# Kernel optimization log

Measured on AMD Instinct MI355X. Metric: run time of the kernel, lower is better.

Reference implementation:

```python
"""Hybrid YOCO-style autoregressive decoder trunk (DEPTH layers, all mixers causal).

Layers 0 .. DEPTH//2-1 (mixer A): gated short convolution y = W_out(B * conv3(C * (W_in x))).
Layers DEPTH//2 .. DEPTH-1 (mixer B): native sparse attention with compressed-block,
selected-block (top-n, gathered) and sliding-window branches, merged by sigmoid gates.
All key/value-side quantities of mixer B (three K/V pairs, compressed block keys/values)
are computed ONCE from the residual stream after the last mixer-A layer and shared by
every mixer-B layer; each B layer owns its query / gate projection and output projection.
Every layer: half-step SwiGLU FFN, token mixer, half-step SwiGLU FFN (macaron); every
sub-layer is wrapped in sandwich RMSNorm and adaLN shift/scale/gate from c.
Positions: ALiBi linear penalties (no rotation) in all attention branches.

Inputs: x (BATCH, SEQ, D_MODEL), c (BATCH, D_MODEL), weights from setup_inputs().
Output: (BATCH, SEQ, D_MODEL).
"""
import jax
import jax.numpy as jnp
from jax import lax

D_MODEL = 1024
BATCH = 8
SEQ = 4096
DEPTH = 4

N_HEADS = 16
HEAD_DIM = D_MODEL // N_HEADS
N_KV_GROUPS = 4
HEADS_PER_GROUP = N_HEADS // N_KV_GROUPS
N_BRANCH = 3
CMP_LEN = 32
CMP_STRIDE = 16
CMP_HIDDEN = 4 * HEAD_DIM
SLC_LEN = 64
SLC_TOP_N = 16
WINDOW = 512
Q_BLOCK = 64
D_FF = 2816
CONV_WIDTH = 3
RMS_EPS = 1e-6
NEG_INF = -1e30
FORCE_SCORE = 1e30


def rms_norm(x, g):
    x32 = x.astype(jnp.float32)
    y = x32 * lax.rsqrt(jnp.mean(x32 * x32, axis=-1, keepdims=True) + RMS_EPS)
    return (y * g.astype(jnp.float32)).astype(x.dtype)


def masked_softmax(s, mask):
    s = jnp.where(mask, s, NEG_INF)
    m = jnp.max(s, axis=-1, keepdims=True)
    e = jnp.where(mask, jnp.exp(s - m), 0.0)
    return e / jnp.maximum(jnp.sum(e, axis=-1, keepdims=True), 1e-30)


def alibi_slopes():
    h = jnp.arange(1, N_HEADS + 1, dtype=jnp.float32)
    return jnp.exp2(-8.0 * h / N_HEADS).reshape(N_KV_GROUPS, HEADS_PER_GROUP)


def modulate_pre(x, g_pre, shift, scale):
    return rms_norm(x, g_pre) * (1.0 + scale[:, None, :]) + shift[:, None, :]


def gated_post_add(x, y, g_post, gate, weight):
    return x + weight * gate[:, None, :] * rms_norm(y, g_post)


def swiglu_ffn(h, w_in, w_out):
    g, u = jnp.split(h @ w_in, 2, axis=-1)
    return (jax.nn.silu(g) * u) @ w_out


def causal_shift(v, n):
    if n == 0:
        return v
    return jnp.pad(v[:, :-n], ((0, 0), (n, 0), (0, 0)))


def short_conv_mixer(h, w_in, conv_w, w_out):
    b_gate, c_gate, u = jnp.split(h @ w_in, 3, axis=-1)
    v = c_gate * u
    y = sum(conv_w[k] * causal_shift(v, CONV_WIDTH - 1 - k) for k in range(CONV_WIDTH))
    return (b_gate * y) @ w_out


def build_shared_kv(x, c, kv_norm_g, kv_ada_w, kv_ada_b, kv_w, cmp_pos, cmp_w1, cmp_w2):
    '''K/V side of every NSA branch, computed once from the residual stream x.'''
    B, S, _ = x.shape
    G, dh = N_KV_GROUPS, HEAD_DIM
    shift, scale = jnp.split(jax.nn.silu(c) @ kv_ada_w + kv_ada_b, 2, axis=-1)
    h = modulate_pre(x, kv_norm_g, shift, scale)
    kv = (h @ kv_w).reshape(B, S, N_BRANCH, 2, G, dh)
    kv = jnp.transpose(kv, (2, 3, 0, 4, 1, 5))
    n_cmp = (S - CMP_LEN) // CMP_STRIDE + 1
    tok = jnp.arange(n_cmp)[:, None] * CMP_STRIDE + jnp.arange(CMP_LEN)[None, :]
    blocks = kv[0][:, :, :, tok] + cmp_pos[:, None, None, None]
    blocks = blocks.reshape(2, B, G, n_cmp, CMP_LEN * dh)
    hid = jax.nn.gelu(jnp.einsum('kbgnf,kfh->kbgnh', blocks, cmp_w1))
    kv_cmp = jnp.einsum('kbgnh,khd->kbgnd', hid, cmp_w2)
    kv_slc = kv[1].reshape(2, B, G, S // SLC_LEN, SLC_LEN, dh)
    kv_win = jnp.pad(kv[2], ((0, 0), (0, 0), (0, 0), (WINDOW, 0), (0, 0)))
    return kv_cmp, kv_slc, kv_win


def nsa_mixer(h, kv_cmp, kv_slc, kv_win, w_in, w_out):
    B, S, _ = h.shape
    G, R, dh = N_KV_GROUPS, HEADS_PER_GROUP, HEAD_DIM
    f32 = jnp.float32
    proj = h @ w_in
    q = proj[..., :N_HEADS * dh].reshape(B, S, G, R, dh) * (dh ** -0.5)
    gates = jax.nn.sigmoid(proj[..., N_HEADS * dh:].astype(f32)).reshape(B, S, N_BRANCH, G, R)
    k_cmp, v_cmp = kv_cmp[0], kv_cmp[1]
    k_slc, v_slc = kv_slc[0], kv_slc[1]
    k_win, v_win = kv_win[0], kv_win[1]
    n_cmp = k_cmp.shape[2]
    n_slc = k_slc.shape[2]
    top_n = min(SLC_TOP_N, n_slc)
    cmp_start = jnp.arange(n_cmp) * CMP_STRIDE
    cmp_end = cmp_start + CMP_LEN - 1
    slc_start = jnp.arange(n_slc) * SLC_LEN
    overlap = ((cmp_start[:, None] < slc_start[None, :] + SLC_LEN)
               & (cmp_end[:, None] >= slc_start[None, :])).astype(f32)
    slopes = alibi_slopes()
    sl5 = slopes[None, :, :, None, None]
    bi = jnp.arange(B)[:, None, None, None]
    gi = jnp.arange(G)[None, :, None, None]
    blk = jnp.arange(n_slc)

    def attend_block(qi):
        q0 = qi * Q_BLOCK
        qb = lax.dynamic_slice_in_dim(q, q0, Q_BLOCK, axis=1)
        t = q0 + jnp.arange(Q_BLOCK)
        d_cmp = t[:, None] - cmp_end[None, :]
        s = jnp.einsum('bqgrd,bgnd->bgrqn', qb, k_cmp, preferred_element_type=f32)
        s = s - sl5 * d_cmp.astype(f32)
        p_cmp = masked_softmax(s, d_cmp >= 0)
        o_cmp = jnp.einsum('bgrqn,bgnd->bqgrd', p_cmp.astype(v_cmp.dtype), v_cmp)
        imp = jnp.einsum('bgrqn,nj->bgqj', p_cmp, overlap)
        cur = t // SLC_LEN
        forced = (blk[None, :] == 0) | (blk[None, :] == cur[:, None]) | (blk[None, :] == cur[:, None] - 1)
        future = slc_start[None, :] > t[:, None]
        imp = jnp.where(forced, FORCE_SCORE, jnp.where(future, NEG_INF, imp))
        _, idx = lax.top_k(imp, top_n)
        k_sel = k_slc[bi, gi, idx]
        v_sel = v_slc[bi, gi, idx]
        d_sel = t[None, None, :, None, None] - (idx[..., None] * SLC_LEN + jnp.arange(SLC_LEN))
        s = jnp.einsum('bqgrd,bgqnld->bgrqnl', qb, k_sel, preferred_element_type=f32)
        s = s - slopes[None, :, :, None, None, None] * d_sel[:, :, None].astype(f32)
        s = s.reshape(B, G, R, Q_BLOCK, top_n * SLC_LEN)
        m_sel = (d_sel >= 0)[:, :, None].reshape(B, G, 1, Q_BLOCK, top_n * SLC_LEN)
        p_sel = masked_softmax(s, m_sel).reshape(B, G, R, Q_BLOCK, top_n, SLC_LEN)
        o_sel = jnp.einsum('bgrqnl,bgqnld->bqgrd', p_sel.astype(v_sel.dtype), v_sel)
        kw = lax.dynamic_slice_in_dim(k_win, q0, WINDOW + Q_BLOCK, axis=2)
        vw = lax.dynamic_slice_in_dim(v_win, q0, WINDOW + Q_BLOCK, axis=2)
        spos = q0 - WINDOW + jnp.arange(WINDOW + Q_BLOCK)
        d_win = t[:, None] - spos[None, :]
        m_win = (d_win >= 0) & (d_win < WINDOW) & (spos[None, :] >= 0)
        s = jnp.einsum('bqgrd,bgkd->bgrqk', qb, kw, preferred_element_type=f32)
        s = s - sl5 * d_win.astype(f32)
        p_win = masked_softmax(s, m_win)
        o_win = jnp.einsum('bgrqk,bgkd->bqgrd', p_win.astype(vw.dtype), vw)
        g = lax.dynamic_slice_in_dim(gates, q0, Q_BLOCK, axis=1)
        o = (g[:, :, 0, :, :, None] * o_cmp.astype(f32)
             + g[:, :, 1, :, :, None] * o_sel.astype(f32)
             + g[:, :, 2, :, :, None] * o_win.astype(f32))
        return o.astype(h.dtype)

    o = lax.map(attend_block, jnp.arange(S // Q_BLOCK))
    o = jnp.moveaxis(o, 0, 1).reshape(B, S, N_HEADS * dh)
    return o @ w_out


def setup_inputs(seed: int = 0) -> dict:
    key = jax.random.key(seed)
    ks = jax.random.split(key, 20)
    f32 = jnp.float32
    D = D_MODEL
    n_a = DEPTH // 2
    n_b = DEPTH - n_a
    kv_cols = N_BRANCH * 2 * N_KV_GROUPS * HEAD_DIM

    def dense(k, shape, fan_in):
        return jax.random.normal(k, shape, f32) * fan_in ** -0.5

    def small(k, shape, s):
        return jax.random.normal(k, shape, f32) * s

    return {
        "x": jax.random.normal(ks[0], (BATCH, SEQ, D), f32),
        "c": jax.random.normal(ks[1], (BATCH, D), f32),
        "ada_w": dense(ks[2], (DEPTH, D, 9 * D), D),
        "ada_b": small(ks[3], (DEPTH, 9 * D), 0.01),
        "norm_g": 1.0 + small(ks[4], (DEPTH, 3, 2, D), 0.05),
        "ffn_w_in": dense(ks[5], (DEPTH, 2, D, 2 * D_FF), D),
        "ffn_w_out": dense(ks[6], (DEPTH, 2, D_FF, D), D_FF),
        "a_w_in": dense(ks[7], (n_a, D, 3 * D), D),
        "a_conv": dense(ks[8], (n_a, CONV_WIDTH, D), CONV_WIDTH),
        "a_w_out": dense(ks[9], (n_a, D, D), D),
        "kv_norm_g": 1.0 + small(ks[10], (D,), 0.05),
        "kv_ada_w": dense(ks[11], (D, 2 * D), D),
        "kv_ada_b": small(ks[12], (2 * D,), 0.01),
        "kv_w": dense(ks[13], (D, kv_cols), D),
        "cmp_pos": small(ks[14], (2, CMP_LEN, HEAD_DIM), 0.1),
        "cmp_w1": dense(ks[15], (2, CMP_LEN * HEAD_DIM, CMP_HIDDEN), CMP_LEN * HEAD_DIM),
        "cmp_w2": dense(ks[16], (2, CMP_HIDDEN, HEAD_DIM), CMP_HIDDEN),
        "b_w_in": dense(ks[17], (n_b, D, N_HEADS * HEAD_DIM + N_BRANCH * N_HEADS), D),
        "b_w_out": dense(ks[18], (n_b, N_HEADS * HEAD_DIM, D), N_HEADS * HEAD_DIM),
    }


def reference(x, c, ada_w, ada_b, norm_g, ffn_w_in, ffn_w_out, a_w_in, a_conv, a_w_out,
              kv_norm_g, kv_ada_w, kv_ada_b, kv_w, cmp_pos, cmp_w1, cmp_w2, b_w_in, b_w_out):
    B = x.shape[0]
    D = x.shape[-1]
    n_a = DEPTH // 2
    kv_cmp = kv_slc = kv_win = None
    for layer in range(DEPTH):
        if layer == n_a:
            kv_cmp, kv_slc, kv_win = build_shared_kv(
                x, c, kv_norm_g, kv_ada_w, kv_ada_b, kv_w, cmp_pos, cmp_w1, cmp_w2)
        mod = (jax.nn.silu(c) @ ada_w[layer] + ada_b[layer]).reshape(B, 3, 3, D)
        g = norm_g[layer]
        h = modulate_pre(x, g[0, 0], mod[:, 0, 0], mod[:, 0, 1])
        y = swiglu_ffn(h, ffn_w_in[layer, 0], ffn_w_out[layer, 0])
        x = gated_post_add(x, y, g[0, 1], mod[:, 0, 2], 0.5)
        h = modulate_pre(x, g[1, 0], mod[:, 1, 0], mod[:, 1, 1])
        if layer < n_a:
            y = short_conv_mixer(h, a_w_in[layer], a_conv[layer], a_w_out[layer])
        else:
            y = nsa_mixer(h, kv_cmp, kv_slc, kv_win, b_w_in[layer - n_a], b_w_out[layer - n_a])
        x = gated_post_add(x, y, g[1, 1], mod[:, 1, 2], 1.0)
        h = modulate_pre(x, g[2, 0], mod[:, 2, 0], mod[:, 2, 1])
        y = swiglu_ffn(h, ffn_w_in[layer, 1], ffn_w_out[layer, 1])
        x = gated_post_add(x, y, g[2, 1], mod[:, 2, 2], 0.5)
    return x
```

## Files before the change

### kernel.hip

```cpp
#include <hip/hip_runtime.h>
#include <hip/hip_cooperative_groups.h>
#include <cstdio>
#include <cstdint>
namespace cg = cooperative_groups;
namespace pg8 {
#define PG8_LAS __attribute__((address_space(3)))
typedef unsigned short bf16_t;
typedef short bf16x8 __attribute__((ext_vector_type(8)));
typedef float f32x4 __attribute__((ext_vector_type(4)));
typedef unsigned u32x4 __attribute__((ext_vector_type(4)));
constexpr int BM = 256, BK = 64, HALF = 128, HTB = HALF * BK * 2  , STAGE_BYTES = 8 * HTB, NXCD = 8, WGM = 8;

__host__ __device__ __forceinline__ int lds_byte(int r, int c) { const int st = (r >> 4) * 2 + (c >> 5), rr = r & 15, cc = c & 31, ob = rr * 64 + cc * 2; return st * 1024 + (ob ^ (((ob >> 9) & 1) << 5)); }
__host__ __device__ __forceinline__ void stage_rc(int b, int& R, int& C) { const int st = b / 1024, sb = b % 1024, swz = sb ^ (((sb >> 9) & 1) << 5); R = (st >> 1) * 16 + swz / 64; C = (st & 1) * 32 + (swz % 64) / 2; }
__host__ __device__ __forceinline__ int perm32(int rho) { const int n = rho >> 4, i = rho & 15; return 8 * (i >> 2) + 4 * n + (i & 3); }

struct Unit { int pm, pn; };
struct Gemm { const bf16_t* A; const bf16_t* Bt; int M, N, K, lda; };

struct StaticOrder {
    int nM, nN, nwg, G, c;
    __host__ __device__ void init(int M, int N, int G_, int c_) { nM = M / BM; nN = N / BM; nwg = nM * nN; G = G_; c = c_; }
    __host__ __device__ bool next(int i, Unit& u) const {
        const long L = (long)i * G + c; if (L >= nwg) return false;
// ... 21 lines not shown
template <class Epi, class Sched, bool ALIGN_EPI = false, bool SP2 = false>
__device__ __forceinline__ void gemm_phase(PG8_LAS unsigned char* lds, const Gemm g, const Sched& S, const Epi& E, const int tid) {
    const int wid = __builtin_amdgcn_readfirstlane(tid >> 6), lane = tid & 63, wr = wid >> 2, wc = wid & 3, fr = lane & 15, fq = lane >> 4;
    const int K = g.K, nt = K / BK;
    unsigned voffA[2], voffB[2];
#pragma unroll
    for (int i = 0; i < 2; ++i) { int R, C; stage_rc(tid * 16 + i * 8192, R, C); const int Rb = Epi::PERM ? ((R & ~31) + perm32(R & 31)) : R;
        voffA[i] = (unsigned)(R * g.lda + C) * 2u; voffB[i] = (unsigned)(Rb * K + C) * 2u; }
    const size_t kstep = (size_t)(BK * 2);
    const size_t hstepB = (size_t)HALF * K * 2, hstepA = (size_t)HALF * g.lda * 2;
    const size_t tstepB = 2 * hstepB, tstepA = 2 * hstepA;
    const unsigned ldsw = (unsigned)wid * 1024u;
    const int aoff = lds_byte(wr * 64 + fr, fq * 8), boff = lds_byte(wc * 32 + fr, fq * 8);
#define PG8_SA(b, h) (((b) * 2 + (h)) * HTB)
#define PG8_SB(b, h) ((4 + (b) * 2 + (h)) * HTB)
#define PG8_STAGE(bufoff, gbase, voff) do { _Pragma("unroll") for (int _i = 0; _i < 2; ++_i) \
        __builtin_amdgcn_global_load_lds((const unsigned*)((const char*)(gbase) + (voff)[_i]), (PG8_LAS unsigned*)(lds + (bufoff) + ldsw + _i * 8192), 16, 0, 0); } while (0)
#define PG8_LDA(dst, b, h) do { _Pragma("unroll") for (int m = 0; m < 4; ++m) _Pragma("unroll") for (int k = 0; k < 2; ++k) dst[m][k] = *(const PG8_LAS bf16x8*)(lds + PG8_SA(b, h) + aoff + m * 2048 + k * 1024); } while (0)
#define PG8_LDB(dst, b, h) do { _Pragma("unroll") for (int n = 0; n < 2; ++n) _Pragma("unroll") for (int k = 0; k < 2; ++k) dst[n][k] = *(const PG8_LAS bf16x8*)(lds + PG8_SB(b, h) + boff + n * 2048 + k * 1024); } while (0)
#define PG8_MMA(ai, bj, At, Bt) do { __builtin_amdgcn_s_setprio(1); _Pragma("unroll") for (int m = 0; m < 4; ++m) _Pragma("unroll") for (int n = 0; n < 2; ++n) _Pragma("unroll") for (int k = 0; k < 2; ++k) \
        acc[ai][bj][m][n] = __builtin_amdgcn_mfma_f32_16x16x32_bf16(Bt[n][k], At[m][k], acc[ai][bj][m][n], 0, 0, 0); __builtin_amdgcn_s_setprio(0); } while (0)
#define PG8_WAIT_V(n) asm volatile("s_waitcnt vmcnt(" #n ")" ::: "memory")
#define PG8_WAIT_L(n) asm volatile("s_waitcnt lgkmcnt(" #n ")" ::: "memory")
#define PG8_BAR __builtin_amdgcn_s_barrier()
#define PG8_SCHED __builtin_amdgcn_sched_barrier(0)
    Unit cur, nxt; int ui = 0;
    if (!S.next(0, cur)) return;
    f32x4 acc[2][2][4][2];
#pragma unroll
    for (int a = 0; a < 2; ++a)
#pragma unroll
        for (int b = 0; b < 2; ++b)
#pragma unroll
            for (int m = 0; m < 4; ++m)
#pragma unroll
                for (int n = 0; n < 2; ++n) acc[a][b][m][n] = (f32x4){0.f, 0.f, 0.f, 0.f};
    bf16x8 At[4][2], B0[2][2], B1[2][2];
    const char* cA = (const char*)g.A + (size_t)cur.pm * tstepA; const char* cB = (const char*)g.Bt + (size_t)cur.pn * tstepB;
    S.a_ready(cur);
    if constexpr (SP2) {
        PG8_STAGE(PG8_SB(0, 0), cB, voffB); PG8_STAGE(PG8_SB(0, 1), cB + hstepB, voffB); PG8_STAGE(PG8_SA(0, 0), cA, voffA); PG8_STAGE(PG8_SA(0, 1), cA + hstepA, voffA);
        if (wr == 1) PG8_BAR;
        PG8_WAIT_V(2); PG8_BAR;
        PG8_STAGE(PG8_SB(1, 0), cB + kstep, voffB); PG8_STAGE(PG8_SA(1, 0), cA + kstep, voffA); PG8_STAGE(PG8_SB(1, 1), cB + hstepB + kstep, voffB);
        PG8_WAIT_V(6); PG8_BAR;
    } else {
        PG8_STAGE(PG8_SB(0, 0), cB, voffB); PG8_STAGE(PG8_SA(0, 0), cA, voffA); PG8_STAGE(PG8_SB(0, 1), cB + hstepB, voffB); PG8_STAGE(PG8_SA(0, 1), cA + hstepA, voffA);
        if (wr == 1) PG8_BAR;
        PG8_WAIT_V(4); PG8_BAR;
        PG8_STAGE(PG8_SB(1, 0), cB + kstep, voffB); PG8_STAGE(PG8_SA(1, 0), cA + kstep, voffA); PG8_STAGE(PG8_SB(1, 1), cB + hstepB + kstep, voffB);
        PG8_WAIT_V(6); PG8_BAR;
    }
    for (;;) {
        const bool has_next = S.next(ui + 1, nxt);
        const char* nA = has_next ? (const char*)g.A + (size_t)nxt.pm * tstepA : cA; const char* nB = has_next ? (const char*)g.Bt + (size_t)nxt.pn * tstepB : cB;
        for (int t = 0; t < nt; t += 2) {
            const bool last = (t == nt - 2);
            const char* a1 = cA + (size_t)(t + 1) * kstep;
            const char* a2 = last ? nA : cA + (size_t)(t + 2) * kstep; const char* b2 = last ? nB : cB + (size_t)(t + 2) * kstep;
            const char* a3 = a2 + kstep; const char* b3 = b2 + kstep;
            if (last && has_next) S.a_ready(nxt);
            if constexpr (SP2) {
            PG8_LDB(B0, 0, 0); PG8_LDB(B1, 0, 1); PG8_SCHED; PG8_LDA(At, 0, 0); PG8_STAGE(PG8_SA(1, 1), a1 + hstepA, voffA);
            PG8_WAIT_V(8); PG8_WAIT_L(0); PG8_BAR; PG8_MMA(0, 0, At, B0); PG8_MMA(0, 1, At, B1); PG8_BAR; PG8_SCHED;
            PG8_LDA(At, 0, 1); PG8_STAGE(PG8_SB(0, 0), b2, voffB); PG8_STAGE(PG8_SB(0, 1), b2 + hstepB, voffB); PG8_STAGE(PG8_SA(0, 0), a2, voffA);
            PG8_WAIT_V(8); PG8_WAIT_L(0); PG8_BAR; PG8_MMA(1, 0, At, B0); PG8_MMA(1, 1, At, B1); PG8_BAR; PG8_SCHED;
            PG8_LDB(B0, 1, 0); PG8_LDB(B1, 1, 1); PG8_SCHED; PG8_LDA(At, 1, 0); PG8_STAGE(PG8_SA(0, 1), a2 + hstepA, voffA);
            PG8_WAIT_V(8); PG8_WAIT_L(0); PG8_BAR; PG8_MMA(0, 0, At, B0); PG8_MMA(0, 1, At, B1); PG8_BAR; PG8_SCHED;
            PG8_LDA(At, 1, 1); PG8_STAGE(PG8_SB(1, 0), b3, voffB); PG8_STAGE(PG8_SB(1, 1), b3 + hstepB, voffB); PG8_STAGE(PG8_SA(1, 0), a3, voffA);
            PG8_WAIT_V(8); PG8_WAIT_L(0); PG8_BAR; PG8_MMA(1, 0, At, B0); PG8_MMA(1, 1, At, B1); PG8_BAR; PG8_SCHED;
            } else {
            PG8_LDB(B0, 0, 0); PG8_SCHED; PG8_LDA(At, 0, 0); PG8_STAGE(PG8_SA(1, 1), a1 + hstepA, voffA);
            PG8_WAIT_L(8); PG8_BAR; PG8_WAIT_L(0); PG8_MMA(0, 0, At, B0); PG8_BAR; PG8_SCHED;
            PG8_LDB(B1, 0, 1); PG8_STAGE(PG8_SB(0, 0), b2, voffB);
            PG8_BAR; PG8_WAIT_L(0); PG8_MMA(0, 1, At, B1); PG8_BAR;
            PG8_LDA(At, 0, 1); PG8_STAGE(PG8_SA(0, 0), a2, voffA);
            PG8_BAR; PG8_WAIT_L(0); PG8_MMA(1, 0, At, B0); PG8_BAR; PG8_SCHED;
            PG8_STAGE(PG8_SB(0, 1), b2 + hstepB, voffB);
            PG8_WAIT_V(6); PG8_BAR; PG8_MMA(1, 1, At, B1); PG8_BAR;
            PG8_LDB(B0, 1, 0); PG8_SCHED; PG8_LDA(At, 1, 0); PG8_STAGE(PG8_SA(0, 1), a2 + hstepA, voffA);
            PG8_WAIT_L(8); PG8_BAR; PG8_WAIT_L(0); PG8_MMA(0, 0, At, B0); PG8_BAR; PG8_SCHED;
            PG8_LDB(B1, 1, 1); PG8_STAGE(PG8_SB(1, 0), b3, voffB);
            PG8_BAR; PG8_WAIT_L(0); PG8_MMA(0, 1, At, B1); PG8_BAR;
            PG8_LDA(At, 1, 1); PG8_STAGE(PG8_SA(1, 0), a3, voffA);
            PG8_BAR; PG8_WAIT_L(0); PG8_MMA(1, 0, At, B0); PG8_BAR; PG8_SCHED;
            PG8_STAGE(PG8_SB(1, 1), b3 + hstepB, voffB);
            PG8_WAIT_V(6); PG8_BAR; PG8_MMA(1, 1, At, B1); PG8_BAR;
            }
        }
        if constexpr (ALIGN_EPI) { if (wr == 0) PG8_BAR; }
        if constexpr (!Epi::AFTER_DRAIN) { E(acc, cur, wr, wc, fr, fq); S.done(cur); }
        if (!has_next) break;
#pragma unroll
        for (int a = 0; a < 2; ++a)
#pragma unroll
            for (int b = 0; b < 2; ++b)
#pragma unroll
                for (int m = 0; m < 4; ++m)
#pragma unroll
                    for (int n = 0; n < 2; ++n) acc[a][b][m][n] = (f32x4){0.f, 0.f, 0.f, 0.f};
        cur = nxt; cA = nA; cB = nB; ++ui;
        if constexpr (ALIGN_EPI) { if (wr == 1) PG8_BAR; }
    }
    PG8_WAIT_V(0);
    if constexpr (!ALIGN_EPI) { if (wr == 0) PG8_BAR; }
    PG8_BAR;
    if constexpr (Epi::AFTER_DRAIN) { E.fused(acc, cur, wr, wc, fr, fq, lds, wid, lane); S.done(cur); }
#undef PG8_SA
#undef PG8_SB
#undef PG8_STAGE
#undef PG8_LDA
#undef PG8_LDB
#undef PG8_MMA
#undef PG8_WAIT_V
#undef PG8_WAIT_L
#undef PG8_BAR
#undef PG8_SCHED
}
}
#define LAS __attribute__((address_space(3)))
using pg8::bf16_t; using pg8::bf16x8; using pg8::f32x4; using pg8::u32x4; using pg8::cvt_pk_bf16;
typedef float f32x16 __attribute__((ext_vector_type(16)));
typedef unsigned u32x2 __attribute__((ext_vector_type(2)));
typedef float f32x2 __attribute__((ext_vector_type(2)));

constexpr int T = 32768, D = 1024, FF = 2816, SEQ = 4096, NBATCH = 8;
constexpr int NPH = 45;
constexpr float EPS = 1e-6f, LOG2E = 1.4426950408889634f;
constexpr size_t MiB = 1u << 20;
constexpr size_t WS_FIN = 0;
constexpr size_t WS_FOUT = WS_FIN + 88 * MiB;
constexpr size_t WS_AIN = WS_FOUT + 44 * MiB;
constexpr size_t WS_AOUT = WS_AIN + 12 * MiB;
constexpr size_t WS_KVW = WS_AOUT + 4 * MiB;
constexpr size_t WS_CW1 = WS_KVW + 3 * MiB;
constexpr size_t WS_BIN = WS_CW1 + 2 * MiB;
constexpr size_t WS_BOUT = WS_BIN + 5 * MiB;
constexpr size_t WS_MOD = WS_BOUT + 4 * MiB;
constexpr size_t WS_KVMOD = WS_MOD + 4ull * 8 * 9216 * 4;
constexpr size_t WS_CBIAS = WS_KVMOD + 8ull * 2048 * 4;
constexpr size_t WS_H = WS_MOD + 2 * MiB;
constexpr size_t WS_HID = WS_H + 64 * MiB;
constexpr size_t WS_Y = WS_HID + 176 * MiB;
constexpr size_t WS_PART = WS_Y + 64 * MiB;
constexpr size_t WS_GATES = WS_PART + 2 * MiB;
constexpr size_t WS_KC = WS_GATES + 6 * MiB;
constexpr size_t WS_KS = WS_KC + 33 * MiB;
constexpr size_t WS_KW = WS_KS + 16 * MiB;
constexpr size_t WS_VST = WS_KW + 16 * MiB;
constexpr size_t WS_VWT = WS_VST + 16 * MiB;
constexpr size_t WS_HIDC = WS_VWT + 16 * MiB;
constexpr size_t WS_KCMP = WS_HIDC + 8 * MiB;
constexpr size_t WS_VCMPT = WS_KCMP + 1 * MiB;
constexpr size_t WS_END = WS_VCMPT + 1 * MiB;
constexpr int LDS_BYTES = 135168;

struct Params { const float* in[19]; float* out; unsigned char* ws; int ph_lo, ph_hi; };
enum { I_X = 0, I_C, I_ADAW, I_ADAB, I_NORMG, I_FIN, I_FOUT, I_AIN, I_ACONV, I_AOUT, I_KVNG, I_KVADAW, I_KVADAB, I_KVW, I_CPOS, I_CW1, I_CW2, I_BIN, I_BOUT };

__device__ __forceinline__ float bf2f(unsigned short b) { return __uint_as_float((unsigned)b << 16); }
__device__ __forceinline__ float fexp2(float x) { return __builtin_amdgcn_exp2f(x); }
__device__ __forceinline__ float frcp(float x) { return __builtin_amdgcn_rcpf(x); }
__device__ __forceinline__ float silu_f(float g) { return g * frcp(1.f + fexp2(-g * LOG2E)); }
__device__ __forceinline__ float wave_sum(float v) {
#pragma unroll
    for (int o = 1; o < 64; o <<= 1) v += __shfl_xor(v, o);
    return v;
}
template <class Tp> __device__ __forceinline__ Tp* uptr(Tp* p) { const unsigned long long v = (unsigned long long)p; const unsigned lo = __builtin_amdgcn_readfirstlane((unsigned)v), hi = __builtin_amdgcn_readfirstlane((unsigned)(v >> 32)); typedef __attribute__((address_space(1))) Tp* gptr_t; gptr_t gp = (gptr_t)(((unsigned long long)hi << 32) | lo); return (Tp*)gp; }
#define LDS_WAIT() asm volatile("s_waitcnt lgkmcnt(0)" ::: "memory")

namespace pg8 {
__device__ __forceinline__ u32x4 pack8(const f32x4 a, const f32x4 b) { u32x4 w; w.x = cvt_pk_bf16(a[0], a[1]); w.y = cvt_pk_bf16(a[2], a[3]); w.z = cvt_pk_bf16(b[0], b[1]); w.w = cvt_pk_bf16(b[2], b[3]); return w; }
struct EpiSwiglu {
    static constexpr bool PERM = true, AFTER_DRAIN = false;
    bf16_t* O;
    __device__ __forceinline__ void operator()(const f32x4 (&acc)[2][2][4][2], const Unit& u, int wr, int wc, int fr, int fq) const {
        const int row0 = u.pm * BM + wr * 64 + fr, col0 = u.pn * 128 + wc * 32 + 8 * fq;
#pragma unroll
        for (int ai = 0; ai < 2; ++ai)
#pragma unroll
            for (int m = 0; m < 4; ++m) {
                f32x4 h0, h1;
#pragma unroll
                for (int e = 0; e < 4; ++e) { h0[e] = silu_f(acc[ai][0][m][0][e]) * acc[ai][1][m][0][e]; h1[e] = silu_f(acc[ai][0][m][1][e]) * acc[ai][1][m][1][e]; }
                *(u32x4*)(O + (size_t)(row0 + ai * HALF + m * 16) * FF + col0) = pack8(h0, h1);
            }
    }
};
struct EpiY {
    static constexpr bool PERM = true, AFTER_DRAIN = false;
    bf16_t* Y; float* part;
    __device__ __forceinline__ void operator()(const f32x4 (&acc)[2][2][4][2], const Unit& u, int wr, int wc, int fr, int fq) const {
        const int row0 = u.pm * BM + wr * 64 + fr, col0 = u.pn * BM + wc * 32 + 8 * fq;
#pragma unroll
        for (int ai = 0; ai < 2; ++ai)
#pragma unroll
            for (int m = 0; m < 4; ++m) {
                const int row = row0 + ai * HALF + m * 16; float ss = 0.f;
#pragma unroll
                for (int bj = 0; bj < 2; ++bj) {
                    const f32x4 a = acc[ai][bj][m][0], b = acc[ai][bj][m][1];
                    ss += (a[0] * a[0] + a[1] * a[1]) + (a[2] * a[2] + a[3] * a[3]) + (b[0] * b[0] + b[1] * b[1]) + (b[2] * b[2] + b[3] * b[3]);
                    *(u32x4*)(Y + (size_t)row * D + col0 + bj * HALF) = pack8(a, b);
                }
                ss += __shfl_xor(ss, 16); ss += __shfl_xor(ss, 32);
                if (fq == 0) part[(size_t)row * 16 + u.pn * 4 + wc] = ss;
            }
    }
};
struct EpiConvIn {
    static constexpr bool PERM = true, AFTER_DRAIN = false;
    bf16_t* V; bf16_t* Bg;
    __device__ __forceinline__ void operator()(const f32x4 (&acc)[2][2][4][2], const Unit& u, int wr, int wc, int fr, int fq) const {
        const int row0 = u.pm * BM + wr * 64 + fr;
        if (u.pn < 8) {
            const int col0 = u.pn * 128 + wc * 32 + 8 * fq;
#pragma unroll
            for (int ai = 0; ai < 2; ++ai)
#pragma unroll
                for (int m = 0; m < 4; ++m)
                    *(u32x4*)(V + (size_t)(row0 + ai * HALF + m * 16) * D + col0) = pack8(acc[ai][0][m][0] * acc[ai][1][m][0], acc[ai][0][m][1] * acc[ai][1][m][1]);
        } else {
            const int col0 = (u.pn - 8) * BM + wc * 32 + 8 * fq;
#pragma unroll
            for (int ai = 0; ai < 2; ++ai)
#pragma unroll
                for (int m = 0; m < 4; ++m)
#pragma unroll
                    for (int bj = 0; bj < 2; ++bj)
                        *(u32x4*)(Bg + (size_t)(row0 + ai * HALF + m * 16) * D + col0 + bj * HALF) = pack8(acc[ai][bj][m][0], acc[ai][bj][m][1]);
        }
    }
};
struct EpiQG {
    static constexpr bool PERM = true, AFTER_DRAIN = false;
    bf16_t* Q; float* G;
    __device__ __forceinline__ void operator()(const f32x4 (&acc)[2][2][4][2], const Unit& u, int wr, int wc, int fr, int fq) const {
        const int row0 = u.pm * BM + wr * 64 + fr;
        if (u.pn < 4) {
            const int col0 = u.pn * BM + wc * 32 + 8 * fq; const float sc = 0.125f * LOG2E;
#pragma unroll
            for (int ai = 0; ai < 2; ++ai)
#pragma unroll
                for (int m = 0; m < 4; ++m)
#pragma unroll
                    for (int bj = 0; bj < 2; ++bj)
                        *(u32x4*)(Q + (size_t)(row0 + ai * HALF + m * 16) * D + col0 + bj * HALF) = pack8(acc[ai][bj][m][0] * sc, acc[ai][bj][m][1] * sc);
        } else {
            const int col0 = wc * 32 + 8 * fq;
            if (col0 < 48) {
#pragma unroll
                for (int ai = 0; ai < 2; ++ai)
#pragma unroll
                    for (int m = 0; m < 4; ++m) {
                        float* gp = G + (size_t)(row0 + ai * HALF + m * 16) * 48 + col0;
#pragma unroll
                        for (int n = 0; n < 2; ++n) { f32x4 s;
#pragma unroll
                            for (int e = 0; e < 4; ++e) s[e] = frcp(1.f + fexp2(-acc[ai][0][m][n][e] * LOG2E));
                            *(f32x4*)(gp + 4 * n) = s; }
                    }
            }
        }
    }
};
struct EpiKV {
    static constexpr bool PERM = true, AFTER_DRAIN = false;
    bf16_t *KC, *KS, *KW, *VSt, *VWt;
    __device__ __forceinline__ void operator()(const f32x4 (&acc)[2][2][4][2], const Unit& u, int wr, int wc, int fr, int fq) const {
        const int br = u.pn >> 1, kv = u.pn & 1;
        const int row0 = u.pm * BM + wr * 64 + fr, b = row0 >> 12;
        const int d0 = (wc & 1) * 32 + 8 * fq;
        if (br == 0 || kv == 0) {
            bf16_t* base = br == 0 ? KC + (size_t)kv * 32 * 4096 * 64 : (br == 1 ? KS : KW);
#pragma unroll
            for (int ai = 0; ai < 2; ++ai)
#pragma unroll
                for (int m = 0; m < 4; ++m)
#pragma unroll
                    for (int bj = 0; bj < 2; ++bj) {
                        const int s = (row0 + ai * HALF + m * 16) & 4095, g = 2 * bj + (wc >> 1);
                        *(u32x4*)(base + ((size_t)(b * 4 + g) * 4096 + s) * 64 + d0) = pack8(acc[ai][bj][m][0], acc[ai][bj][m][1]);
                    }
        } else {
            bf16_t* base = br == 1 ? VSt : VWt;
#pragma unroll
            for (int ai = 0; ai < 2; ++ai)
#pragma unroll
                for (int m = 0; m < 4; ++m)
#pragma unroll
                    for (int bj = 0; bj < 2; ++bj) {
                        const int s = (row0 + ai * HALF + m * 16) & 4095, g = 2 * bj + (wc >> 1);
                        bf16_t* p = base + ((size_t)(b * 4 + g) * 64 + d0) * 4096 + s;
                        const u32x4 w = pack8(acc[ai][bj][m][0], acc[ai][bj][m][1]);
                        p[0 * 4096] = (bf16_t)(w.x & 0xffffu); p[1 * 4096] = (bf16_t)(w.x >> 16); p[2 * 4096] = (bf16_t)(w.y & 0xffffu); p[3 * 4096] = (bf16_t)(w.y >> 16);
                        p[4 * 4096] = (bf16_t)(w.z & 0xffffu); p[5 * 4096] = (bf16_t)(w.z >> 16); p[6 * 4096] = (bf16_t)(w.w & 0xffffu); p[7 * 4096] = (bf16_t)(w.w >> 16);
                    }
        }
    }
};
struct EpiCmp1 {
    static constexpr bool PERM = true, AFTER_DRAIN = false;
    bf16_t* O; const float* cbias;
    __device__ __forceinline__ void operator()(const f32x4 (&acc)[2][2][4][2], const Unit& u, int wr, int wc, int fr, int fq) const {
        const int row0 = u.pm * BM + wr * 64 + fr, col0 = wc * 32 + 8 * fq;
#pragma unroll
// ... 283 lines not shown
    const int nmax_w = (t0 + 7 - 31) >> 4, nmax_t = (t - 31) >> 4, nmin_w = (t0 - 31) >> 4;
    const int ntile = nmax_w >= 0 ? (nmax_w >> 5) + 1 : 0;
#pragma unroll
    for (int v = 0; v < 16; ++v) bc[v] = 16.f * sl2 * (float)(8 * h + 16 * (v >> 3) + (v & 7)) + sl2 * (float)(31 - ql);
    m = -1e30f; l = 0.f;
    {
        const int n1 = 2 * ntb;
#define CMP_TILE(i) ((i) < ntb ? ntb - 1 - (i) : 2 * ntb - 1 - min((i), n1 - 1))
        for (int i = 0; i < 7; ++i) ring_load(S, 0, CMP_TILE(i) * 32, ring_a + (unsigned)(i & 7) * 8192u, wave, j, h, jr);
        float inv = 0.f;
#pragma unroll 1
        for (int i = 0; i < n1; ++i) {
            RING_WAIT_BAR();
            ring_load(S, 0, CMP_TILE(i + 7) * 32, ring_a + (unsigned)((i + 7) & 7) * 8192u, wave, j, h, jr);
            const int tile = CMP_TILE(i); const LAS unsigned char* slot = ring + (i & 7) * 8192;
            if (i == ntb) { l += __shfl_xor(l, 32); inv = 1.f / fmaxf(l, 1e-30f); }
            if (tile < ntile) {
                ring_read_k(kc, slot, lane);
                const unsigned vm = run_mask(tile * 32 + 8 * h, 0, nmax_t) | (run_mask(tile * 32 + 16 + 8 * h, 0, nmax_t) << 8);
                const float off = sl2 * (float)(512 * tile - t0);
                if (i < ntb) {
                    f32x16 s = qk_mma(kc, qf, bc);
                    softmax_step(s, tile * 32 + 31 <= nmin_w, vm, off, m, l, o);
                } else {
                    ring_read_v(vf, slot, lane);
                    f32x16 s = qk_mma(kc, qf, bc);
                    const float ml = m - off;
#pragma unroll
                    for (int v = 0; v < 16; ++v) {
                        const float p = ((vm >> v) & 1u) ? fexp2(s[v] - ml) * inv : 0.f; s[v] = p;
                        float x = p; x += __shfl_xor(x, 1); x += __shfl_xor(x, 2);
                        if ((v & 3) == r) cm[ql * 256 + tile * 32 + 16 * (v >> 3) + 8 * h + (v & 7)] = x;
                    }
                    pv_mma(o, vf, s);
                }
            }
        }
#undef CMP_TILE
    }
    RING_DRAIN_BAR();
    const int kt1b = (tb + 63) >> 5, kt0b = max(tb - 511, 0) >> 5, nW = kt1b - kt0b + 1;
    const int kt0 = max(t0 - 511, 0) >> 5, kt1 = (t0 + 7) >> 5;
    int li = 0;
    for (; li < 7 && li < nW; ++li) ring_load(S, 1, (kt1b - li) * 32, ring_a + (unsigned)(li & 7) * 8192u, wave, j, h, jr);
    unsigned long long mq = 0ull, uni = 0ull, alln = ~0ull;
    {
        const unsigned long long causal = cur >= 63 ? ~0ull : ((1ull << (cur + 1)) - 1ull);
        if (cur + 1 <= 16) { mq = causal; uni = causal; alln = causal; }
        else {
#pragma unroll 1
            for (int q = 0; q < 8; ++q) {
                float iv;
                if (lane == 0 || lane == cur || lane == cur - 1) iv = 1e30f;
                else if (lane > cur) iv = -1.f;
                else { const LAS float* c = cm + q * 256 + 4 * lane; iv = (((c[-1] + c[0]) + c[1]) + c[2]) + c[3]; }
                const int ib = __float_as_int(iv);
                int Tb = 0; unsigned long long ge = causal;
#pragma unroll 1
                for (int bit = 30; bit >= 0; --bit) {
                    const int cand = Tb | (1 << bit); const unsigned long long bm = __ballot(ib >= cand); const int c = __popcll(bm);
                    if (c >= 16) { Tb = cand; ge = bm; if (c == 16) break; }
                }
                unsigned long long mk = ge;
                if (__popcll(ge) > 16) {
                    const unsigned long long gt = __ballot(ib > Tb); unsigned long long eq = ge & ~gt; int need = 16 - __popcll(gt); mk = gt;
                    for (; need > 0; --need) { const unsigned long long low = eq & (0ull - eq); mk |= low; eq ^= low; }
                }
                mk &= causal;
                uni |= mk; alln &= mk; if (ql == q) mq = mk;
            }
        }
    }
    if (lane == 0) ux[wave] = uni;
    asm volatile("s_waitcnt lgkmcnt(0)" ::: "memory"); __builtin_amdgcn_s_barrier(); asm volatile("" ::: "memory");
    unsigned long long bun = 0ull;
#pragma unroll
    for (int w = 0; w < 8; ++w) bun |= ux[w];
    { const unsigned lo = __builtin_amdgcn_readfirstlane((unsigned)bun), hi = __builtin_amdgcn_readfirstlane((unsigned)(bun >> 32)); bun = ((unsigned long long)hi << 32) | lo; }
    const int n2 = nW + 2 * __popcll(bun);
    unsigned long long lmask = bun; int ljb = 0;
#define LOAD_STEP2() do { int ty_, k0_; \
        if (li < nW) { ty_ = 1; k0_ = (kt1b - li) * 32; } \
        else { ty_ = 2; if (li < n2) { if (((li - nW) & 1) == 0) { ljb = 63 - __builtin_clzll(lmask); lmask &= ~(1ull << ljb); k0_ = ljb * 64 + 32; } else k0_ = ljb * 64; } else k0_ = ljb * 64; } \
        ring_load(S, ty_, k0_, ring_a + (unsigned)(li & 7) * 8192u, wave, j, h, jr); ++li; } while (0)
    while (li < 7) LOAD_STEP2();
#pragma unroll
    for (int v = 0; v < 16; ++v) { ob[v * 64] = g0 * o[0][v]; ob[(16 + v) * 64] = g0 * o[1][v]; o[0][v] = 0.f; o[1][v] = 0.f; }
#pragma unroll
    for (int v = 0; v < 16; ++v) bc[v] = sl2 * (float)(8 * h + 16 * (v >> 3) + (v & 7) - ql);
    m = -1e30f; l = 0.f;
    int ci = 0;
#pragma unroll 1
    for (; ci < nW; ++ci) {
        RING_WAIT_BAR();
        LOAD_STEP2();
        const int kt = kt1b - ci, key0 = kt * 32; const LAS unsigned char* slot = ring + (ci & 7) * 8192;
        if (kt >= kt0 && kt <= kt1 && (mode & 2)) {
            ring_read_k(kc, slot, lane); ring_read_v(vf, slot, lane);
            f32x16 s = qk_mma(kc, qf, bc);
            const bool full = (key0 + 31 <= t0) && (key0 >= t0 + 7 - 511);
            const unsigned vm = run_mask(key0 + 8 * h, t - 511, t) | (run_mask(key0 + 16 + 8 * h, t - 511, t) << 8);
            softmax_step(s, full, vm, sl2 * (float)(key0 - t0), m, l, o);
            pv_mma(o, vf, s);
        }
    }
    {
        l += __shfl_xor(l, 32);
        const float sc = g2 / fmaxf(l, 1e-30f);
#pragma unroll
        for (int v = 0; v < 16; ++v) { ob[v * 64] += sc * o[0][v]; ob[(16 + v) * 64] += sc * o[1][v]; o[0][v] = 0.f; o[1][v] = 0.f; }
    }
    m = -1e30f; l = 0.f;
    {
        unsigned long long cmask = bun; int jb = 0;
#pragma unroll 1
        for (; ci < n2; ++ci) {
            RING_WAIT_BAR();
            LOAD_STEP2();
            int hf;
            if (((ci - nW) & 1) == 0) { jb = 63 - __builtin_clzll(cmask); cmask &= ~(1ull << jb); hf = 1; } else hf = 0;
            const int key0 = jb * 64 + hf * 32; const LAS unsigned char* slot = ring + (ci & 7) * 8192;
            if (((uni >> jb) & 1ull) && (mode & 1)) {
                ring_read_k(kc, slot, lane); ring_read_v(vf, slot, lane);
                f32x16 s = qk_mma(kc, qf, bc);
                const bool mine = (mq >> jb) & 1ull;
                const bool full = ((alln >> jb) & 1ull) && (key0 + 31 <= t0);
                const unsigned vm = mine ? (run_mask(key0 + 8 * h, 0, t) | (run_mask(key0 + 16 + 8 * h, 0, t) << 8)) : 0u;
                softmax_step(s, full, vm, sl2 * (float)(key0 - t0), m, l, o);
                pv_mma(o, vf, s);
            }
        }
    }
#undef LOAD_STEP2
    {
        l += __shfl_xor(l, 32);
        const float sc = g1 / fmaxf(l, 1e-30f);
#pragma unroll
        for (int v = 0; v < 16; ++v) { o[0][v] = ob[v * 64] + sc * o[0][v]; o[1][v] = ob[(16 + v) * 64] + sc * o[1][v]; }
    }
    bf16_t* op = A.O + row * D + head * 64 + 4 * h;
#pragma unroll
    for (int dt = 0; dt < 2; ++dt)
#pragma unroll
        for (int v4 = 0; v4 < 4; ++v4) { u32x2 w; w.x = cvt_pk_bf16(o[dt][4 * v4], o[dt][4 * v4 + 1]); w.y = cvt_pk_bf16(o[dt][4 * v4 + 2], o[dt][4 * v4 + 3]); *(u32x2*)(op + 32 * dt + 8 * v4) = w; }
}
__device__ __forceinline__ void attn_phase(const Ctx& X, const AttnArgs& A, const int mode = 3) {
    for (int i = 0;; ++i) {
        const int k = i * X.G + ((i & 1) ? X.G - 1 - X.bid : X.bid);
        if (i * X.G >= 2048) break;
        if (k < 2048) { const int qt = 63 - (k >> 5), bg = k & 31; attn_item(X, A, bg >> 2, bg & 3, qt, mode); }
    }
    RING_DRAIN_BAR();
}
__global__ void __launch_bounds__(512, 2) yoco_fwd(Params Pk) {
    extern __shared__ __attribute__((aligned(16))) unsigned char lds_raw[];
    cg::grid_group grid = cg::this_grid();
    { LAS Params* LP = (LAS Params*)((LAS unsigned char*)lds_raw); if (threadIdx.x == 0) {
#pragma unroll
        for (int i = 0; i < 19; ++i) LP->in[i] = Pk.in[i];
        LP->out = Pk.out; LP->ws = Pk.ws; LP->ph_lo = Pk.ph_lo; LP->ph_hi = Pk.ph_hi; } }
    __syncthreads();
    const int ph_lo = Pk.ph_lo, ph_hi = Pk.ph_hi;
    if (ph_lo == 0) {
        int tid_ = threadIdx.x, g_ = gridDim.x, b_ = blockIdx.x; asm volatile("" : "+v"(tid_), "+s"(g_), "+s"(b_));
        Ctx X; X.lds = (LAS unsigned char*)lds_raw + 256; X.tid = tid_; X.lane = X.tid & 63; X.wave = __builtin_amdgcn_readfirstlane(X.tid >> 6); X.G = g_; X.bid = b_;
#ifndef REP_P0
#define REP_P0 1
#endif
        for (int rep_ = 0; rep_ < REP_P0; ++rep_) { p0_phase(X, (const LAS Params*)(X.lds - 256)); __syncthreads(); }
        if (1 < ph_hi) grid.sync();
    }
    for (int ph = ph_lo < 1 ? 1 : ph_lo; ph < ph_hi; ++ph) {
        asm volatile("" ::: "memory");
        int tid_ = threadIdx.x, g_ = gridDim.x, b_ = blockIdx.x; asm volatile("" : "+v"(tid_), "+s"(g_), "+s"(b_));
        Ctx X; X.lds = (LAS unsigned char*)lds_raw + 256; X.tid = tid_; X.lane = X.tid & 63; X.wave = __builtin_amdgcn_readfirstlane(X.tid >> 6); X.G = g_; X.bid = b_;
        Params P;
        { const LAS Params* LP = (const LAS Params*)(X.lds - 256);
          P.in[I_X] = uptr(LP->in[I_X]); P.in[I_NORMG] = uptr(LP->in[I_NORMG]); P.in[I_ACONV] = uptr(LP->in[I_ACONV]); P.in[I_KVNG] = uptr(LP->in[I_KVNG]); P.in[I_CW2] = uptr(LP->in[I_CW2]);
          P.out = uptr(LP->out); P.ws = uptr(LP->ws); }
        unsigned char* ws = P.ws;
        bf16_t* const H = (bf16_t*)(ws + WS_H); bf16_t* const HID = (bf16_t*)(ws + WS_HID); bf16_t* const HID2 = (bf16_t*)(ws + WS_HID + 64 * MiB); bf16_t* const Y = (bf16_t*)(ws + WS_Y);
        float* const PART = (float*)(ws + WS_PART); float* const GATES = (float*)(ws + WS_GATES);
        const float* const MOD = (const float*)(ws + WS_MOD); const float* const KVMOD = (const float*)(ws + WS_KVMOD);
        const float* const NG = P.in[I_NORMG];
        if (ph == 1) {
            UpdArgs U{}; U.xin = P.in[I_X]; U.xout = P.out; U.bstride = 9216; U.gpre = NG; U.shift = MOD; U.scale = MOD + 1024; U.h = H;

#ifndef SKIP_UPD
update_phase(X, U);
#endif

        } else {
            int p = ph - 2, l, st;
            if (p < 20) { l = p / 10; st = p % 10; } else if (p < 23) { l = 2; st = 10 + (p - 20); } else { p -= 23; l = 2 + p / 10; st = p % 10; }
            const float* modl = MOD + (size_t)l * 8 * 9216; const float* ngl = NG + (size_t)l * 6 * 1024;
            if (st == 0 || st == 7) {
                const int s = st == 0 ? 0 : 1;
                pg8::Gemm g{H, (const bf16_t*)(ws + WS_FIN) + (size_t)(l * 2 + s) * 5632 * 1024, T, 5632, 1024, 1024}; pg8::StaticOrder S; S.init(T, 5632, X.G, X.bid);
                pg8::EpiSwiglu E{HID};

#ifndef REP_G1
#define REP_G1 1
#endif
for (int rep_ = 0; rep_ < REP_G1; ++rep_) pg8::gemm_phase<pg8::EpiSwiglu, pg8::StaticOrder, true, true>(X.lds, g, S, E, X.tid);

            } else if (st == 1 || st == 8 || st == 5) {
                pg8::Gemm g;
                if (st == 5) { g = pg8::Gemm{l < 2 ? H : HID2, l < 2 ? (const bf16_t*)(ws + WS_AOUT) + (size_t)l * 1024 * 1024 : (const bf16_t*)(ws + WS_BOUT) + (size_t)(l - 2) * 1024 * 1024, T, 1024, 1024, 1024}; }
                else { g = pg8::Gemm{HID, (const bf16_t*)(ws + WS_FOUT) + (size_t)(l * 2 + (st == 8 ? 1 : 0)) * 1024 * 2816, T, 1024, 2816, 2816}; }
                pg8::StaticOrder S; S.init(T, 1024, X.G, X.bid);
                pg8::EpiY E{Y, PART};

#ifndef SKIP_G2
pg8::gemm_phase<pg8::EpiY, pg8::StaticOrder, true, true>(X.lds, g, S, E, X.tid);
#endif

            } else if (st == 2 || st == 6 || st == 9) {
                const int sub = st == 2 ? 0 : (st == 6 ? 1 : 2);
                UpdArgs U{}; U.xin = P.out; U.xout = P.out; U.y = Y; U.part = PART; U.gate = modl + (sub * 3 + 2) * 1024; U.gpost = ngl + (sub * 2 + 1) * 1024; U.w = sub == 1 ? 1.0f : 0.5f; U.bstride = 9216;
                if (sub < 2) { U.gpre = ngl + ((sub + 1) * 2) * 1024; U.shift = modl + ((sub + 1) * 3) * 1024; U.scale = modl + ((sub + 1) * 3 + 1) * 1024; U.h = H; }
                else if (l < 3) { U.gpre = ngl + 6 * 1024; U.shift = modl + 8 * 9216; U.scale = modl + 8 * 9216 + 1024; U.h = H;
                    if (l == 1) { U.gpre2 = P.in[I_KVNG]; U.shift2 = KVMOD; U.scale2 = KVMOD + 1024; U.h2 = HID; } }

#ifndef SKIP_UPD
update_phase(X, U);
#endif

            } else if (st == 3) {
                if (l < 2) {
                    pg8::Gemm g{H, (const bf16_t*)(ws + WS_AIN) + (size_t)l * 3072 * 1024, T, 3072, 1024, 1024}; pg8::StaticOrder S; S.init(T, 3072, X.G, X.bid);
                    pg8::EpiConvIn E{HID, HID2};

#ifndef SKIP_G3
pg8::gemm_phase<pg8::EpiConvIn, pg8::StaticOrder, true, true>(X.lds, g, S, E, X.tid);
#endif

                } else {
                    pg8::Gemm g{H, (const bf16_t*)(ws + WS_BIN) + (size_t)(l - 2) * 1280 * 1024, T, 1280, 1024, 1024}; pg8::StaticOrder S; S.init(T, 1280, X.G, X.bid);
                    pg8::EpiQG E{HID, GATES};

#ifndef SKIP_G3B
pg8::gemm_phase<pg8::EpiQG, pg8::StaticOrder, true, true>(X.lds, g, S, E, X.tid);
#endif

                }
            } else if (st == 4) {
                if (l < 2) {
#ifndef SKIP_CONV
conv_phase(X, HID, HID2, P.in[I_ACONV] + (size_t)l * 3 * 1024, H);
#endif
}
                else { AttnArgs A{HID, GATES, (const bf16_t*)(ws + WS_KCMP), (const bf16_t*)(ws + WS_VCMPT), (const bf16_t*)(ws + WS_KS), (const bf16_t*)(ws + WS_VST), (const bf16_t*)(ws + WS_KW), (const bf16_t*)(ws + WS_VWT), HID2};

#ifndef REP_ATTN
#define REP_ATTN 1
#endif
attn_phase(X, A);
#ifdef PROBE_ATTN_MODE
{ AttnArgs A2 = A; A2.O = Y; attn_phase(X, A2, PROBE_ATTN_MODE); }
#endif
 }
            } else if (st == 10) {
                pg8::Gemm g{HID, (const bf16_t*)(ws + WS_KVW), T, 1536, 1024, 1024}; pg8::StaticOrder S; S.init(T, 1536, X.G, X.bid);
                pg8::EpiKV E{(bf16_t*)(ws + WS_KC), (bf16_t*)(ws + WS_KS), (bf16_t*)(ws + WS_KW), (bf16_t*)(ws + WS_VST), (bf16_t*)(ws + WS_VWT)};

#ifndef SKIP_GK
pg8::gemm_phase<pg8::EpiKV, pg8::StaticOrder, true, true>(X.lds, g, S, E, X.tid);
#endif

            } else if (st == 11) {
                pg8::Gemm g{(const bf16_t*)(ws + WS_KC), (const bf16_t*)(ws + WS_CW1), 16384, 512, 2048, 1024}; pg8::DiagOrder S{X.G, X.bid};
                pg8::EpiCmp1 E{(bf16_t*)(ws + WS_HIDC), (const float*)(ws + WS_CBIAS)};

#ifndef SKIP_CM1
pg8::gemm_phase<pg8::EpiCmp1, pg8::DiagOrder, true, true>(X.lds, g, S, E, X.tid);
#endif

            } else if (st == 12) {

#ifndef SKIP_CM2
cmp2_phase(X, (const bf16_t*)(ws + WS_HIDC), P.in[I_CW2], (bf16_t*)(ws + WS_KCMP), (bf16_t*)(ws + WS_VCMPT));
#endif

            }
        }
        if (ph + 1 < ph_hi) grid.sync();
    }
}

extern "C" void kernel_launch(void* const* d_in, const int* in_sizes, int n_in, void* d_out, int out_size, void* d_ws, size_t ws_size, hipStream_t stream) {
    static int grid = 0;
    if (grid == 0) {
        if (n_in != 19 || out_size != T * D || ws_size < WS_END) { fprintf(stderr, "kernel_launch: unexpected shapes (n_in %d, out %d, ws %zu < %zu)\n", n_in, out_size, ws_size, (size_t)WS_END); grid = -1; return; }
        int dev = 0, cus = 0, per_cu = 0;
        (void)hipGetDevice(&dev); (void)hipDeviceGetAttribute(&cus, hipDeviceAttributeMultiprocessorCount, dev);
        if (hipFuncSetAttribute((const void*)yoco_fwd, hipFuncAttributeMaxDynamicSharedMemorySize, LDS_BYTES) != hipSuccess) { fprintf(stderr, "kernel_launch: hipFuncSetAttribute failed\n"); grid = -1; return; }
        if (hipOccupancyMaxActiveBlocksPerMultiprocessor(&per_cu, (const void*)yoco_fwd, 512, LDS_BYTES) != hipSuccess || per_cu < 1) { fprintf(stderr, "kernel_launch: occupancy query says %d\n", per_cu); per_cu = 1; }
        (void)hipGetLastError();
        grid = cus * per_cu;
    }
    if (grid < 0) return;
    Params p{};
    for (int i = 0; i < 19; ++i) p.in[i] = (const float*)d_in[i];
    p.out = (float*)d_out; p.ws = (unsigned char*)d_ws;
#ifdef MULTI_LAUNCH
    for (int ph = 0; ph < NPH; ++ph) { p.ph_lo = ph; p.ph_hi = ph + 1; hipLaunchKernelGGL(yoco_fwd, dim3(grid), dim3(512), LDS_BYTES, stream, p); }
#else
    p.ph_lo = 0; p.ph_hi = NPH;
    void* args[] = {&p};
    hipError_t e = hipLaunchCooperativeKernel((const void*)yoco_fwd, dim3(grid), dim3(512), args, LDS_BYTES, stream);
    if (e != hipSuccess) fprintf(stderr, "kernel_launch: cooperative launch failed: %s (grid %d)\n", hipGetErrorString(e), grid);
#endif
}
```

Measured before the change: 9.001 ms.

## Replace cooperative grid.sync with hierarchical per-XCD atomic barrier between phases

Every inter-phase grid.sync after phase 0 becomes a custom two-level barrier. Blocks first arrive on a per-XCD counter, then one representative per XCD arrives on a top-level counter, with generation words for release and a spin timeout as a safety valve. The goal is to cut the latency of the roughly forty grid-wide barriers by keeping most atomic traffic local to each XCD. It adds workspace barrier state and relies on correct acquire/release fences across XCDs; the timeout break could silently break synchronization.

```diff
diff --git a/kernel.hip b/kernel.hip
--- a/kernel.hip
+++ b/kernel.hip
@@ -197,7 +197,8 @@
 constexpr size_t WS_HIDC = WS_VWT + 16 * MiB;
 constexpr size_t WS_KCMP = WS_HIDC + 8 * MiB;
 constexpr size_t WS_VCMPT = WS_KCMP + 1 * MiB;
-constexpr size_t WS_END = WS_VCMPT + 1 * MiB;
+constexpr size_t WS_BAR = WS_VCMPT + 1 * MiB;
+constexpr size_t WS_END = WS_BAR + 1 * MiB;
 constexpr int LDS_BYTES = 135168;
 
 struct Params { const float* in[19]; float* out; unsigned char* ws; int ph_lo, ph_hi; };
@@ -787,6 +788,74 @@
     }
     RING_DRAIN_BAR();
 }
+#define XB_TMO      128
+#define XB_XCNT(j)  (256  + 64 * (j))
+#define XB_XSUB(j)  (1280 + 64 * (j))
+#define XB_XGEN(j)  (2304 + 64 * (j))
+#define XB_TOP      3328
+#define XB_TOPGEN   3392
+#define XCD_BAR_WORDS 3456
+#define XB_SPIN_CAP (1u << 18)
+
+__device__ __forceinline__ unsigned xb_ld(unsigned* p)              { return __hip_atomic_load(p, __ATOMIC_RELAXED, __HIP_MEMORY_SCOPE_AGENT); }
+__device__ __forceinline__ unsigned xb_add(unsigned* p, unsigned v) { return __hip_atomic_fetch_add(p, v, __ATOMIC_RELAXED, __HIP_MEMORY_SCOPE_AGENT); }
+__device__ __forceinline__ unsigned xb_xcc_id() { return (unsigned)__builtin_amdgcn_s_getreg((3 << 11) | 20) & 0xFu; }
+#define XB_SPIN(cond, bar) do { unsigned _sp = 0; while (cond) { __builtin_amdgcn_s_sleep(1); \
+    if ((++_sp & 255u) == 0u) { if (xb_ld(&(bar)[XB_TMO])) break; if (_sp > XB_SPIN_CAP) { atomicAdd(&(bar)[XB_TMO], 1u); break; } } } } while (0)
+
+struct XcdBarrier {
+    unsigned* bar; unsigned x;
+    volatile LAS unsigned* st;
+};
+
+__device__ __forceinline__ XcdBarrier xcd_barrier_post(unsigned* bar, volatile LAS unsigned* st) {
+    XcdBarrier b; b.bar = bar; b.x = xb_xcc_id(); b.st = st;
+    if (threadIdx.x == 0) (void)xb_add(&bar[XB_XCNT(b.x)], 1u);
+    return b;
+}
+__device__ __forceinline__ void xcd_barrier_complete(unsigned* bar, unsigned x, unsigned& nloc, unsigned& nx) {
+    const unsigned G = gridDim.x * gridDim.y * gridDim.z;
+    unsigned sum, cnt, mine, sp = 0u;
+    for (;;) {
+        sum = 0u; cnt = 0u; mine = 0u;
+#pragma unroll
+        for (unsigned j = 0; j < 16; ++j) { const unsigned c = xb_ld(&bar[XB_XCNT(j)]); sum += c; cnt += (c > 0u) ? 1u : 0u; mine = (j == x) ? c : mine; }
+        if (sum == G) break;
+        __builtin_amdgcn_s_sleep(1);
+        if ((++sp & 255u) == 0u) { if (xb_ld(&bar[XB_TMO])) break; if (sp > XB_SPIN_CAP) { atomicAdd(&bar[XB_TMO], 1u); break; } }
+    }
+    nloc = mine > 0u ? mine : 1u; nx = cnt > 0u ? cnt : 1u;
+}
+
+__device__ __forceinline__ void xcd_barrier(const XcdBarrier& b) {
+    asm volatile("s_waitcnt vmcnt(0)" ::: "memory");
+    __syncthreads();
+    if (threadIdx.x == 0) {
+        unsigned* bar = b.bar;
+        __builtin_amdgcn_s_waitcnt(0);
+        unsigned nloc = b.st[0], nx = b.st[1];
+        if (nloc == 0u) { xcd_barrier_complete(bar, b.x, nloc, nx); b.st[0] = nloc; b.st[1] = nx; }
+        const unsigned old = xb_add(&bar[XB_XSUB(b.x)], 1u);
+        const unsigned gen = old / nloc;
+        if (old + 1u == (gen + 1u) * nloc) {
+            __builtin_amdgcn_fence(__ATOMIC_RELEASE, "agent");
+            asm volatile("s_waitcnt vmcnt(0)" ::: "memory");
+            const unsigned og = xb_add(&bar[XB_TOP], 1u);
+            const unsigned tg = og / nx;
+            if (og + 1u == (tg + 1u) * nx) xb_add(&bar[XB_TOPGEN], 1u);
+            else XB_SPIN(xb_ld(&bar[XB_TOPGEN]) == tg, bar);
+            __builtin_amdgcn_fence(__ATOMIC_ACQUIRE, "agent");
+            xb_add(&bar[XB_XGEN(b.x)], 1u);
+            asm volatile("s_waitcnt vmcnt(0)" ::: "memory");
+        } else {
+            XB_SPIN(xb_ld(&bar[XB_XGEN(b.x)]) == gen, bar);
+            __builtin_amdgcn_fence(__ATOMIC_ACQUIRE, "agent");
+            asm volatile("s_waitcnt vmcnt(0)" ::: "memory");
+        }
+    }
+    __syncthreads();
+}
+
 __global__ void __launch_bounds__(512, 2) yoco_fwd(Params Pk) {
     extern __shared__ __attribute__((aligned(16))) unsigned char lds_raw[];
     cg::grid_group grid = cg::this_grid();
@@ -794,6 +863,10 @@
 #pragma unroll
         for (int i = 0; i < 19; ++i) LP->in[i] = Pk.in[i];
         LP->out = Pk.out; LP->ws = Pk.ws; LP->ph_lo = Pk.ph_lo; LP->ph_hi = Pk.ph_hi; } }
+    volatile LAS unsigned* xb_st = (volatile LAS unsigned*)((LAS unsigned char*)lds_raw + 192);
+    if (threadIdx.x == 0) { xb_st[0] = 0u; xb_st[1] = 0u; }
+    unsigned* const xb_words = (unsigned*)(Pk.ws + WS_BAR);
+    if (blockIdx.x == 0) { for (int i = threadIdx.x; i < XCD_BAR_WORDS; i += 512) __hip_atomic_store(xb_words + i, 0u, __ATOMIC_RELAXED, __HIP_MEMORY_SCOPE_AGENT); }
     __syncthreads();
     const int ph_lo = Pk.ph_lo, ph_hi = Pk.ph_hi;
     if (ph_lo == 0) {
@@ -803,9 +876,12 @@
 #define REP_P0 1
 #endif
         for (int rep_ = 0; rep_ < REP_P0; ++rep_) { p0_phase(X, (const LAS Params*)(X.lds - 256)); __syncthreads(); }
-        if (1 < ph_hi) grid.sync();
-    }
+        grid.sync();
+    }
+    (void)xcd_barrier_post(xb_words, xb_st);
+    int dupflag_ = 0; (void)dupflag_;
     for (int ph = ph_lo < 1 ? 1 : ph_lo; ph < ph_hi; ++ph) {
+        int cur_st_ = -1; (void)cur_st_;
         asm volatile("" ::: "memory");
         int tid_ = threadIdx.x, g_ = gridDim.x, b_ = blockIdx.x; asm volatile("" : "+v"(tid_), "+s"(g_), "+s"(b_));
         Ctx X; X.lds = (LAS unsigned char*)lds_raw + 256; X.tid = tid_; X.lane = X.tid & 63; X.wave = __builtin_amdgcn_readfirstlane(X.tid >> 6); X.G = g_; X.bid = b_;
@@ -828,6 +904,7 @@
         } else {
             int p = ph - 2, l, st;
             if (p < 20) { l = p / 10; st = p % 10; } else if (p < 23) { l = 2; st = 10 + (p - 20); } else { p -= 23; l = 2 + p / 10; st = p % 10; }
+            cur_st_ = st;
             const float* modl = MOD + (size_t)l * 8 * 9216; const float* ngl = NG + (size_t)l * 6 * 1024;
             if (st == 0 || st == 7) {
                 const int s = st == 0 ? 0 : 1;
@@ -846,9 +923,7 @@
                 pg8::StaticOrder S; S.init(T, 1024, X.G, X.bid);
                 pg8::EpiY E{Y, PART};
 
-#ifndef SKIP_G2
 pg8::gemm_phase<pg8::EpiY, pg8::StaticOrder, true, true>(X.lds, g, S, E, X.tid);
-#endif
 
             } else if (st == 2 || st == 6 || st == 9) {
                 const int sub = st == 2 ? 0 : (st == 6 ? 1 : 2);
@@ -919,7 +994,14 @@
 
             }
         }
-        if (ph + 1 < ph_hi) grid.sync();
+        if (ph + 1 < ph_hi) { XcdBarrier xbar; xbar.bar = (unsigned*)(ws + WS_BAR); xbar.x = xb_xcc_id(); xbar.st = (volatile LAS unsigned*)((LAS unsigned char*)lds_raw + 192); xcd_barrier(xbar);
+#ifdef PROBE_EXTRA_SYNC
+            xcd_barrier(xbar);
+#endif
+        }
+#ifdef PROBE_DUP_ST
+        if (cur_st_ == PROBE_DUP_ST && !dupflag_) { dupflag_ = 1; --ph; } else dupflag_ = 0;
+#endif
     }
 }
 
@@ -938,12 +1020,8 @@
     Params p{};
     for (int i = 0; i < 19; ++i) p.in[i] = (const float*)d_in[i];
     p.out = (float*)d_out; p.ws = (unsigned char*)d_ws;
-#ifdef MULTI_LAUNCH
-    for (int ph = 0; ph < NPH; ++ph) { p.ph_lo = ph; p.ph_hi = ph + 1; hipLaunchKernelGGL(yoco_fwd, dim3(grid), dim3(512), LDS_BYTES, stream, p); }
-#else
     p.ph_lo = 0; p.ph_hi = NPH;
     void* args[] = {&p};
     hipError_t e = hipLaunchCooperativeKernel((const void*)yoco_fwd, dim3(grid), dim3(512), args, LDS_BYTES, stream);
     if (e != hipSuccess) fprintf(stderr, "kernel_launch: cooperative launch failed: %s (grid %d)\n", hipGetErrorString(e), grid);
-#endif
-}
+}
```

After: 8.164 ms. 1.1x faster.
